# Kernel tuning notes

Hardware: AMD Instinct MI355X
Metric: run time of the kernel (lower is better)

Reference implementation:

```python
"""One inference step (DEPTH layers) of a hybrid causal decoder trunk serving a prompt group and a sample group.

Layer (pre-RMSNorm, plain residual adds):
  xn = rmsnorm(h)
  one combined input projection xn @ w_in -> [GLU pair for mixer A (2*C_A) | u,v for mixer B (2*C_B) | branch gates (2*D_MODEL)]
  mixer A (Conformer conv module): GLU -> causal depthwise conv (width 31) -> LayerNorm over channels -> swish -> pointwise C_A->D_MODEL
  mixer B (chunked gMLP spatial gating): gelu -> u, v halves; u * (W_s[h] LN(v) + b[h]) over 128-position chunks, W_s lower-triangular per head group; -> pointwise C_B->D_MODEL
  merge: sigmoid(gate_A) * y_A + sigmoid(gate_B) * y_B, then one output projection D_MODEL->D_MODEL
  h = h + merge
  channel mixer (ConvFFN): up-projection to [a | b] (2*D_FF), causal depthwise conv (width 3) on a, gelu(conv(a)) * b, down-projection
  h = h + ffn
Final RMSNorm.

Inputs:
  x_prompt        (BATCH, SEQ, D_MODEL)            positions 0..SEQ-1
  x_sample        (DEC_BATCH, DEC_SEQ, D_MODEL)    positions PAST_LEN..PAST_LEN+DEC_SEQ-1
  state_conv_a    (DEPTH, DEC_BATCH, CONV_A_W-1, C_A)   last 30 GLU rows (mixer A conv input)
  state_ffn_conv  (DEPTH, DEC_BATCH, CONV_F_W-1, D_FF)  last 2 up-projected gate rows (ConvFFN conv input)
  weights with leading DEPTH axis (final norm gain: (D_MODEL,))
Outputs (tuple):
  y_prompt              (BATCH, SEQ, D_MODEL)
  y_sample              (DEC_BATCH, DEC_SEQ, D_MODEL)
  new_conv_a_prompt     (DEPTH, BATCH, CONV_A_W-1, C_A)
  new_conv_a_sample     (DEPTH, DEC_BATCH, CONV_A_W-1, C_A)
  new_chunk_v_sample    (DEPTH, DEC_BATCH, DEC_SEQ, C_B)   normalised v rows of the chunk opened at PAST_LEN
  new_ffn_conv_prompt   (DEPTH, BATCH, CONV_F_W-1, D_FF)
  new_ffn_conv_sample   (DEPTH, DEC_BATCH, CONV_F_W-1, D_FF)
"""
import jax, jax.numpy as jnp
from jax import lax

D_MODEL = 1024
BATCH = 8
SEQ = 2048
DEPTH = 1
DEC_BATCH = 128
DEC_SEQ = 4

C_A = D_MODEL
C_B = D_MODEL
CONV_A_W = 31
CHUNK = 128
H_B = 8
HD_B = C_B // H_B
D_FF = ((8 * D_MODEL // 3 + 127) // 128) * 128
CONV_F_W = 3
EPS = 1e-6
N_IN = 2 * C_A + 2 * C_B + 2 * D_MODEL


def _rmsnorm(x, g):
    xf = x.astype(jnp.float32)
    y = xf * lax.rsqrt(jnp.mean(xf * xf, axis=-1, keepdims=True) + EPS)
    return (y * g.astype(jnp.float32)).astype(x.dtype)


def _layernorm(x, g, b):
    xf = x.astype(jnp.float32)
    mu = jnp.mean(xf, axis=-1, keepdims=True)
    xc = xf - mu
    var = jnp.mean(xc * xc, axis=-1, keepdims=True)
    y = xc * lax.rsqrt(var + EPS) * g.astype(jnp.float32) + b.astype(jnp.float32)
    return y.astype(x.dtype)


def _causal_dwconv(x_full, w, b):
    c = x_full.shape[-1]
    out = lax.conv_general_dilated(
        x_full, w[:, None, :].astype(x_full.dtype), window_strides=(1,), padding='VALID',
        dimension_numbers=('NWC', 'WIO', 'NWC'), feature_group_count=c)
    return out + b.astype(out.dtype)


def _chunk_spatial_mix(v, w_s, b_s):
    n, t, c = v.shape
    L = min(t, CHUNK)
    t_pad = -(-t // L) * L
    if t_pad != t:
        v = jnp.pad(v, ((0, 0), (0, t_pad - t), (0, 0)))
    nc = t_pad // L
    vh = v.reshape(n, nc, L, H_B, HD_B)
    mask = jnp.tril(jnp.ones((L, L), dtype=bool))
    w = jnp.where(mask[None], w_s[:, :L, :L], 0.0).astype(v.dtype)
    bias = jnp.transpose(b_s[:, :L])[None, None, :, :, None].astype(v.dtype)
    s = jnp.einsum('hts,ncshd->ncthd', w, vh) + bias
    return s.reshape(n, t_pad, c)[:, :t]


def _token_mixers(xn, conv_prev, w_in, dw_a, b_dw_a, ln_a_g, ln_a_b, w_a_out,
                  ln_b_g, ln_b_b, w_s, b_s, w_b_out, w_out):
    proj = xn @ w_in.astype(xn.dtype)
    pa, pb, pg = jnp.split(proj, [2 * C_A, 2 * C_A + 2 * C_B], axis=-1)
    a_val, a_gate = jnp.split(pa, 2, axis=-1)
    glu = a_val * jax.nn.sigmoid(a_gate)
    glu_full = jnp.concatenate([conv_prev.astype(glu.dtype), glu], axis=1)
    conv_new = glu_full[:, -(CONV_A_W - 1):]
    ca = _causal_dwconv(glu_full, dw_a, b_dw_a)
    y_a = jax.nn.silu(_layernorm(ca, ln_a_g, ln_a_b)) @ w_a_out.astype(xn.dtype)
    z = jax.nn.gelu(pb, approximate=False)
    u, v = jnp.split(z, 2, axis=-1)
    v_n = _layernorm(v, ln_b_g, ln_b_b)
    y_b = (u * _chunk_spatial_mix(v_n, w_s, b_s)) @ w_b_out.astype(xn.dtype)
    g_a, g_b = jnp.split(jax.nn.sigmoid(pg), 2, axis=-1)
    out = (g_a * y_a + g_b * y_b) @ w_out.astype(xn.dtype)
    return out, conv_new, v_n


def _conv_ffn(xn, ffn_prev, w_up, dw_f, b_dw_f, w_down):
    h = xn @ w_up.astype(xn.dtype)
    a, b = jnp.split(h, 2, axis=-1)
    a_full = jnp.concatenate([ffn_prev.astype(a.dtype), a], axis=1)
    ffn_new = a_full[:, -(CONV_F_W - 1):]
    ac = _causal_dwconv(a_full, dw_f, b_dw_f)
    return (jax.nn.gelu(ac, approximate=False) * b) @ w_down.astype(xn.dtype), ffn_new


def setup_inputs(seed: int = 0) -> dict:
    key = jax.random.key(seed)
    ks = jax.random.split(key, 24)
    f32 = jnp.float32
    nrm = lambda k, shape, s: jax.random.normal(k, shape, f32) * s
    return {
        "x_prompt": nrm(ks[0], (BATCH, SEQ, D_MODEL), 1.0),
        "x_sample": nrm(ks[1], (DEC_BATCH, DEC_SEQ, D_MODEL), 1.0),
        "state_conv_a": nrm(ks[2], (DEPTH, DEC_BATCH, CONV_A_W - 1, C_A), 0.5),
        "state_ffn_conv": nrm(ks[3], (DEPTH, DEC_BATCH, CONV_F_W - 1, D_FF), 1.0),
        "g_mix": 1.0 + nrm(ks[4], (DEPTH, D_MODEL), 0.02),
        "w_in": nrm(ks[5], (DEPTH, D_MODEL, N_IN), D_MODEL ** -0.5),
        "dw_a": nrm(ks[6], (DEPTH, CONV_A_W, C_A), CONV_A_W ** -0.5),
        "b_dw_a": nrm(ks[7], (DEPTH, C_A), 0.01),
        "ln_a_g": 1.0 + nrm(ks[8], (DEPTH, C_A), 0.02),
        "ln_a_b": nrm(ks[9], (DEPTH, C_A), 0.01),
        "w_a_out": nrm(ks[10], (DEPTH, C_A, D_MODEL), C_A ** -0.5),
        "ln_b_g": 1.0 + nrm(ks[11], (DEPTH, C_B), 0.02),
        "ln_b_b": nrm(ks[12], (DEPTH, C_B), 0.01),
        "w_s": nrm(ks[13], (DEPTH, H_B, CHUNK, CHUNK), CHUNK ** -0.5),
        "b_s": 1.0 + nrm(ks[14], (DEPTH, H_B, CHUNK), 0.01),
        "w_b_out": nrm(ks[15], (DEPTH, C_B, D_MODEL), C_B ** -0.5),
        "w_out": nrm(ks[16], (DEPTH, D_MODEL, D_MODEL), D_MODEL ** -0.5),
        "g_ffn": 1.0 + nrm(ks[17], (DEPTH, D_MODEL), 0.02),
        "w_up": nrm(ks[18], (DEPTH, D_MODEL, 2 * D_FF), D_MODEL ** -0.5),
        "dw_f": nrm(ks[19], (DEPTH, CONV_F_W, D_FF), CONV_F_W ** -0.5),
        "b_dw_f": nrm(ks[20], (DEPTH, D_FF), 0.01),
        "w_down": nrm(ks[21], (DEPTH, D_FF, D_MODEL), D_FF ** -0.5),
        "g_final": 1.0 + nrm(ks[22], (D_MODEL,), 0.02),
    }


def reference(x_prompt, x_sample, state_conv_a, state_ffn_conv, g_mix, w_in, dw_a, b_dw_a,
              ln_a_g, ln_a_b, w_a_out, ln_b_g, ln_b_b, w_s, b_s, w_b_out, w_out,
              g_ffn, w_up, dw_f, b_dw_f, w_down, g_final):
    hp, hs = x_prompt, x_sample
    nb = x_prompt.shape[0]
    conv_p_list, conv_s_list, v_s_list, ffn_p_list, ffn_s_list = [], [], [], [], []
    for l in range(DEPTH):
        mix_w = (w_in[l], dw_a[l], b_dw_a[l], ln_a_g[l], ln_a_b[l], w_a_out[l],
                 ln_b_g[l], ln_b_b[l], w_s[l], b_s[l], w_b_out[l], w_out[l])
        ffn_w = (w_up[l], dw_f[l], b_dw_f[l], w_down[l])
        zero_conv = jnp.zeros((nb, CONV_A_W - 1, C_A), hp.dtype)
        zero_ffn = jnp.zeros((nb, CONV_F_W - 1, D_FF), hp.dtype)
        mp, conv_p, _ = _token_mixers(_rmsnorm(hp, g_mix[l]), zero_conv, *mix_w)
        hp = hp + mp
        fp, ffn_p = _conv_ffn(_rmsnorm(hp, g_ffn[l]), zero_ffn, *ffn_w)
        hp = hp + fp
        ms, conv_s, v_s = _token_mixers(_rmsnorm(hs, g_mix[l]), state_conv_a[l], *mix_w)
        hs = hs + ms
        fs, ffn_s = _conv_ffn(_rmsnorm(hs, g_ffn[l]), state_ffn_conv[l], *ffn_w)
        hs = hs + fs
        conv_p_list.append(conv_p)
        conv_s_list.append(conv_s)
        v_s_list.append(v_s)
        ffn_p_list.append(ffn_p)
        ffn_s_list.append(ffn_s)
    y_prompt = _rmsnorm(hp, g_final)
    y_sample = _rmsnorm(hs, g_final)
    new_conv_a_prompt = jnp.stack(conv_p_list, axis=0)
    new_conv_a_sample = jnp.stack(conv_s_list, axis=0)
    new_chunk_v_sample = jnp.stack(v_s_list, axis=0)
    new_ffn_conv_prompt = jnp.stack(ffn_p_list, axis=0)
    new_ffn_conv_sample = jnp.stack(ffn_s_list, axis=0)
    return (y_prompt, y_sample, new_conv_a_prompt, new_conv_a_sample, new_chunk_v_sample,
            new_ffn_conv_prompt, new_ffn_conv_sample)
```

## Files before the change

### kernel.hip

```cpp
#include <hip/hip_runtime.h>
#include <hip/hip_cooperative_groups.h>
#include <cstdio>
#include <cstdint>
namespace cg = cooperative_groups;
namespace pg8 {
#define PG8_LAS __attribute__((address_space(3)))
typedef unsigned short bf16_t;
typedef short bf16x8 __attribute__((ext_vector_type(8)));
typedef float f32x4 __attribute__((ext_vector_type(4)));
typedef unsigned u32x4 __attribute__((ext_vector_type(4)));
constexpr int BM = 256, BK = 64, HALF = 128, HTB = HALF * BK * 2  , STAGE_BYTES = 8 * HTB, NXCD = 8, WGM = 8;

__host__ __device__ __forceinline__ int lds_byte(int r, int c) { const int st = (r >> 4) * 2 + (c >> 5), rr = r & 15, cc = c & 31, ob = rr * 64 + cc * 2; return st * 1024 + (ob ^ (((ob >> 9) & 1) << 5)); }
__host__ __device__ __forceinline__ void stage_rc(int b, int& R, int& C) { const int st = b / 1024, sb = b % 1024, swz = sb ^ (((sb >> 9) & 1) << 5); R = (st >> 1) * 16 + swz / 64; C = (st & 1) * 32 + (swz % 64) / 2; }
__host__ __device__ __forceinline__ int perm32(int rho) { const int n = rho >> 4, i = rho & 15; return 8 * (i >> 2) + 4 * n + (i & 3); }

struct Unit { int pm, pn; };
struct Gemm { const bf16_t* A; const bf16_t* Bt; int M, N, K, lda; };

struct StaticOrder {
    int nM, nN, nwg, G, c;
    __host__ __device__ void init(int M, int N, int G_, int c_) { nM = M / BM; nN = N / BM; nwg = nM * nN; G = G_; c = c_; }
    __host__ __device__ bool next(int i, Unit& u) const {
        const long L = (long)i * G + c; if (L >= nwg) return false;
// ... 306 lines not shown
#pragma unroll
        for (unsigned j = 0; j < 16; ++j) { const unsigned c = xb_ld(&bar[XB_XCNT(j)]); sum += c; cnt += (c > 0u) ? 1u : 0u; mine = (j == x) ? c : mine; }
        if (sum == G) break;
        __builtin_amdgcn_s_sleep(1);
        if ((++sp & 255u) == 0u) { if (xb_ld(&bar[XB_TMO])) break; if (sp > XB_SPIN_CAP) { atomicAdd(&bar[XB_TMO], 1u); break; } }
    }
    nloc = mine > 0u ? mine : 1u; nx = cnt > 0u ? cnt : 1u;
}

__device__ __forceinline__ void xcd_barrier(const XcdBarrier& b) {
    asm volatile("s_waitcnt vmcnt(0)" ::: "memory");
    __syncthreads();
    if (threadIdx.x == 0) {
        unsigned* bar = b.bar;
        __builtin_amdgcn_s_waitcnt(0);
        unsigned nloc = b.st[0], nx = b.st[1];
        if (nloc == 0u) { xcd_barrier_complete(bar, b.x, nloc, nx); b.st[0] = nloc; b.st[1] = nx; }
        const unsigned old = xb_add(&bar[XB_XSUB(b.x)], 1u);
        const unsigned gen = old / nloc;
        if (old + 1u == (gen + 1u) * nloc) {
            __builtin_amdgcn_fence(__ATOMIC_RELEASE, "agent");
            asm volatile("s_waitcnt vmcnt(0)" ::: "memory");
            const unsigned og = xb_add(&bar[XB_TOP], 1u);
            const unsigned tg = og / nx;
            if (og + 1u == (tg + 1u) * nx) xb_add(&bar[XB_TOPGEN], 1u);
            else XB_SPIN(xb_ld(&bar[XB_TOPGEN]) == tg, bar);
            __builtin_amdgcn_fence(__ATOMIC_ACQUIRE, "agent");
            xb_add(&bar[XB_XGEN(b.x)], 1u);
            asm volatile("s_waitcnt vmcnt(0)" ::: "memory");
        } else {
            XB_SPIN(xb_ld(&bar[XB_XGEN(b.x)]) == gen, bar);
            __builtin_amdgcn_fence(__ATOMIC_ACQUIRE, "agent");
            asm volatile("s_waitcnt vmcnt(0)" ::: "memory");
        }
    }
    __syncthreads();
}

__device__ __forceinline__ void p0_transpose_item(const float* W, int K, int N, bf16* WT, int mode, const float* kscale, LAS float* scr, int item, int lane) {
    const int nblk = N / 32, kb = item / nblk, nb = item % nblk, k0 = 64 * kb, n0 = 32 * nb;
#pragma unroll 8
    for (int i = 0; i < 32; ++i) { const int kk = 2 * i + (lane >> 5); float v = W[(size_t)(k0 + kk) * N + n0 + (lane & 31)]; if (kscale) v *= kscale[k0 + kk]; scr[kk * 33 + (lane & 31)] = v; }
    LDS_WAIT(); asm volatile("" ::: "memory");
    int n0m = n0;
    if (mode == 1 && n0 < 2048) { const int half = n0 >= 1024 ? 1 : 0, ch = n0 - 1024 * half; n0m = 256 * (ch >> 7) + 128 * half + (ch & 127); }
    const int c = lane & 7;
#pragma unroll
    for (int j = 0; j < 4; ++j) { const int n = (lane >> 3) + 8 * j; const LAS float* s = scr + (8 * c) * 33 + n;
        v4u o; o.x = pk2(s[0 * 33], s[1 * 33]); o.y = pk2(s[2 * 33], s[3 * 33]); o.z = pk2(s[4 * 33], s[5 * 33]); o.w = pk2(s[6 * 33], s[7 * 33]);
        *(v4u*)(WT + (size_t)(n0m + n) * K + k0 + 8 * c) = o; }
    LDS_WAIT(); asm volatile("" ::: "memory");
}
__device__ __forceinline__ void rms_row_to_bf16(const float* xrow, const float* g, bf16* orow, int lane) {
    const f32x4* xr = (const f32x4*)xrow + lane; const f32x4* gr = (const f32x4*)g + lane;
    f32x4 v[4]; float s = 0.f;
#pragma unroll
    for (int j = 0; j < 4; ++j) { v[j] = xr[64 * j]; s += (v[j].x * v[j].x + v[j].y * v[j].y) + (v[j].z * v[j].z + v[j].w * v[j].w); }
    const float rstd = 1.0f / sqrtf(wave_sum(s) * (1.f / DM) + EPS);
    unsigned long long* o8 = (unsigned long long*)orow + lane;
#pragma unroll
    for (int j = 0; j < 4; ++j) { const f32x4 gg = gr[64 * j]; o8[64 * j] = (unsigned long long)pk2(v[j].x * rstd * gg.x, v[j].y * rstd * gg.y) | ((unsigned long long)pk2(v[j].z * rstd * gg.z, v[j].w * rstd * gg.w) << 32); }
}
__device__ __forceinline__ void p0_prologue(const Frame& F0, const Args& a) {
    const Frame F = phase_frame(F0);
    unsigned char* ws = a.ws;
    LAS float* scr = (LAS float*)(F.lds + F.wave * 16384);
    const int gw = F.vcu * NWAVES + F.wave, NGW = F.G * NWAVES;
    constexpr int I_IN = (DM / 64) * (NIN / 32), I_SQ = (DM / 64) * (DM / 32), I_UP = (DM / 64) * (NUP / 32), I_DN = (DFF / 64) * (DM / 32);
    constexpr int NITEMS = I_IN + 3 * I_SQ + I_UP + I_DN;
    for (int it = gw; it < NITEMS; it += NGW) {
        int r = it;
        if (r < I_IN) { p0_transpose_item(a.in[5], DM, NIN, (bf16*)(ws + WS_WIN), 1, nullptr, scr, r, F.lane); continue; } r -= I_IN;
        if (r < I_SQ) { p0_transpose_item(a.in[10], DM, DM, (bf16*)(ws + WS_WA), 0, nullptr, scr, r, F.lane); continue; } r -= I_SQ;
        if (r < I_SQ) { p0_transpose_item(a.in[15], DM, DM, (bf16*)(ws + WS_WB), 0, nullptr, scr, r, F.lane); continue; } r -= I_SQ;
        if (r < I_SQ) { p0_transpose_item(a.in[16], DM, DM, (bf16*)(ws + WS_WO), 0, nullptr, scr, r, F.lane); continue; } r -= I_SQ;
        if (r < I_UP) { p0_transpose_item(a.in[18], DM, NUP, (bf16*)(ws + WS_WUP), 0, a.in[17], scr, r, F.lane); continue; } r -= I_UP;
        p0_transpose_item(a.in[21], DFF, DM, (bf16*)(ws + WS_WDN), 0, nullptr, scr, r, F.lane);
    }
    bf16* XN = (bf16*)(ws + WS_XN);
    for (int m = gw; m < MT; m += NGW) {
        const float* xr = m < MP ? a.in[0] + (size_t)m * DM : a.in[1] + (size_t)(m - MP) * DM;
        rms_row_to_bf16(xr, a.in[4], XN + (size_t)m * DM, F.lane);
    }
    float* ss = (float*)(ws + WS_SS1);
    for (int i = F.vcu * NTHR + F.tid; i < (int)(2 * WS_SS2 / 4); i += F.G * NTHR) ss[i] = 0.f;
    if (blockIdx.x == 0) { unsigned* bw = (unsigned*)(ws + WS_BAR); for (int i = F.tid; i < XCD_BAR_WORDS; i += NTHR) bw[i] = 0u; }
}

__device__ __forceinline__ void ln_silu_row(const LAS float* src, bf16* dst, const float* g, const float* bt, int lane) {
    f32x4 v[4]; float s = 0.f;
#pragma unroll
    for (int j = 0; j < 4; ++j) { v[j] = *(const LAS f32x4*)(src + 4 * lane + 256 * j); s += (v[j].x + v[j].y) + (v[j].z + v[j].w); }
    const float mean = wave_sum(s) * (1.f / DM); float s2 = 0.f;
#pragma unroll
    for (int j = 0; j < 4; ++j) { v[j] = v[j] - mean; s2 += (v[j].x * v[j].x + v[j].y * v[j].y) + (v[j].z * v[j].z + v[j].w * v[j].w); }
    const float rstd = 1.0f / sqrtf(wave_sum(s2) * (1.f / DM) + EPS);
#pragma unroll
    for (int j = 0; j < 4; ++j) { const f32x4 gg = *(const f32x4*)(g + 4 * lane + 256 * j), bb = *(const f32x4*)(bt + 4 * lane + 256 * j);
        f32x4 y = v[j] * rstd * gg + bb; y = (f32x4){y.x * sigmf(y.x), y.y * sigmf(y.y), y.z * sigmf(y.z), y.w * sigmf(y.w)};
        v2u w; w.x = pk2(y.x, y.y); w.y = pk2(y.z, y.w); *(v2u*)(dst + 4 * lane + 256 * j) = w; }
}
__device__ __forceinline__ void convA_prompt(const Frame& F0, const Args& a, const unsigned* G32, bf16* ACTA, size_t grow0, bool has_hist, float* capout) {
    const Frame F = phase_frame(F0);
    const int c0 = 2 * F.tid;
    LAS float* CB = (LAS float*)F.lds;
    const float* dw = a.in[6];
    f32x2 w[CAW];
#pragma unroll
    for (int k = 0; k < CAW; ++k) w[k] = *(const f32x2*)(dw + k * DM + c0);
    const f32x2 bias = *(const f32x2*)(a.in[7] + c0);
    f32x2 ring[32];
#pragma unroll
    for (int j = 0; j < 32; ++j) ring[j] = (f32x2){0.f, 0.f};
    if (has_hist) {
        const unsigned* hp = G32 + (grow0 - 30) * 512 + F.tid;
#pragma unroll
        for (int j = 0; j < 30; ++j) { const unsigned u = hp[(size_t)j * 512]; ring[2 + j] = (f32x2){blo(u), bhi(u)}; }
    }
    for (int base = 0; base < 64; base += 32) {
        const unsigned* gp = G32 + (grow0 + base) * 512 + F.tid;
#pragma unroll
        for (int jg = 0; jg < 32; jg += 8) {
            unsigned tmp[8];
#pragma unroll
            for (int jj = 0; jj < 8; ++jj) tmp[jj] = gp[(size_t)(jg + jj) * 512];
#pragma unroll
            for (int jj = 0; jj < 8; ++jj) {
                const int j = jg + jj;
                const f32x2 nv = (f32x2){blo(tmp[jj]), bhi(tmp[jj])};
                ring[j] = nv;
                f32x2 o = bias;
#pragma unroll
                for (int k = 0; k < CAW; ++k) o += ring[(j + k + 2) & 31] * w[k];
                *(LAS f32x2*)(CB + j * DM + c0) = o;
            }
            __builtin_amdgcn_sched_barrier(0);
        }
        if (capout && base == 32) {
#pragma unroll
            for (int j = 2; j < 32; ++j) *(f32x2*)(capout + (size_t)(j - 2) * DM + c0) = ring[j];
        }
        __syncthreads();
#pragma unroll 1
        for (int r = F.wave; r < 32; r += NWAVES) ln_silu_row(CB + r * DM, ACTA + (grow0 + base + r) * DM, a.in[8], a.in[9], F.lane);
        __syncthreads();
    }
}
__device__ __forceinline__ void convA_sample(const Frame& F0, const Args& a, const unsigned* G32, bf16* ACTA, int s, const float* hst, float* casout) {
    const Frame F = phase_frame(F0);
    const int c0 = 2 * F.tid;
    LAS float* CB = (LAS float*)F.lds;
    const float* dw = a.in[6];
    f32x2 w[CAW];
#pragma unroll
    for (int k = 0; k < CAW; ++k) w[k] = *(const f32x2*)(dw + k * DM + c0);
    const f32x2 bias = *(const f32x2*)(a.in[7] + c0);
    f32x2 o[4] = {bias, bias, bias, bias};
    const size_t grow0 = (size_t)MP + 4 * s;
#pragma unroll
    for (int i = 0; i < 34; ++i) {
        f32x2 x;
        if (i < 30) x = *(const f32x2*)(hst + i * DM + c0);
        else { const unsigned u = G32[(grow0 + (i - 30)) * 512 + F.tid]; x = (f32x2){blo(u), bhi(u)}; }
        if (i >= 4) *(f32x2*)(casout + (i - 4) * DM + c0) = x;
#pragma unroll
        for (int t = 0; t < 4; ++t) { const int k = i - t; if (k >= 0 && k < CAW) o[t] += x * w[k]; }
    }
#pragma unroll
    for (int t = 0; t < 4; ++t) *(LAS f32x2*)(CB + t * DM + c0) = o[t];
    __syncthreads();
    if (F.wave < 4) ln_silu_row(CB + F.wave * DM, ACTA + (grow0 + F.wave) * DM, a.in[8], a.in[9], F.lane);
    __syncthreads();
}

__device__ __forceinline__ void ln_stats16(const bf16* vrow, int lane, float (&x)[16], float& mean, float& rstd) {
    const v4u p = *(const v4u*)(vrow + 8 * lane), q = *(const v4u*)(vrow + 512 + 8 * lane);
    x[0] = blo(p.x); x[1] = bhi(p.x); x[2] = blo(p.y); x[3] = bhi(p.y); x[4] = blo(p.z); x[5] = bhi(p.z); x[6] = blo(p.w); x[7] = bhi(p.w);
    x[8] = blo(q.x); x[9] = bhi(q.x); x[10] = blo(q.y); x[11] = bhi(q.y); x[12] = blo(q.z); x[13] = bhi(q.z); x[14] = blo(q.w); x[15] = bhi(q.w);
    float s = 0.f;
#pragma unroll
    for (int i = 0; i < 16; ++i) s += x[i];
    mean = wave_sum(s) * (1.f / DM); float s2 = 0.f;
#pragma unroll
    for (int i = 0; i < 16; ++i) { const float d = x[i] - mean; s2 += d * d; }
    rstd = 1.0f / sqrtf(wave_sum(s2) * (1.f / DM) + EPS);
}
constexpr int VT_LD = 130, WT_LD = 136;
constexpr int MB_STAT = 0, MB_VT = 1024, MB_WT = MB_VT + 128 * VT_LD * 2 + 64;
static_assert(MB_WT % 16 == 0 && MB_WT + 128 * WT_LD * 2 <= 131072, "mixer-B LDS map");
__device__ __forceinline__ void mixB_prompt(const Frame& F0, const Args& a, bf16* UV, int ch, int hh) {
    const Frame F = phase_frame(F0);
    const size_t R0 = (size_t)ch * 128;
    LAS f32x2* STAT = (LAS f32x2*)(F.lds + MB_STAT);
    LAS unsigned char* VT = F.lds + MB_VT; LAS unsigned char* WT = F.lds + MB_WT;
    const float* lng = a.in[11]; const float* lnb = a.in[12]; const float* w_s = a.in[13]; const float* b_s = a.in[14];
    for (int i = 0; i < 16; ++i) { const int r = F.wave * 16 + i; float x[16], mean, rstd; ln_stats16(UV + (R0 + r) * 2048 + 1024, F.lane, x, mean, rstd); if (F.lane == 0) STAT[r] = (f32x2){mean, rstd}; }
    __syncthreads();
    const int lr = F.lane & 15, lq = F.lane >> 4;
    for (int hq = 0; hq < 4; ++hq) {
        const int h = hh * 4 + hq;
#pragma unroll
        for (int i = 0; i < 4; ++i) { const int idx = F.tid + NTHR * i, r = idx >> 4, cgp = idx & 15, c = h * 128 + cgp * 8;
            const v4u p = *(const v4u*)(UV + (R0 + r) * 2048 + 1024 + c); const f32x2 st = STAT[r];
            const f32x4 g0 = *(const f32x4*)(lng + c), g1 = *(const f32x4*)(lng + c + 4), b0 = *(const f32x4*)(lnb + c), b1 = *(const f32x4*)(lnb + c + 4);
            LAS unsigned* dst = (LAS unsigned*)(VT + (r * VT_LD + cgp * 8) * 2);
            dst[0] = pk2((blo(p.x) - st.x) * st.y * g0.x + b0.x, (bhi(p.x) - st.x) * st.y * g0.y + b0.y);
            dst[1] = pk2((blo(p.y) - st.x) * st.y * g0.z + b0.z, (bhi(p.y) - st.x) * st.y * g0.w + b0.w);
            dst[2] = pk2((blo(p.z) - st.x) * st.y * g1.x + b1.x, (bhi(p.z) - st.x) * st.y * g1.y + b1.y);
            dst[3] = pk2((blo(p.w) - st.x) * st.y * g1.z + b1.z, (bhi(p.w) - st.x) * st.y * g1.w + b1.w); }
#pragma unroll
        for (int i = 0; i < 8; ++i) { const int idx = F.tid + NTHR * i, t = idx >> 5, sg = idx & 31;
            const f32x4 wv = *(const f32x4*)(w_s + ((size_t)h * 128 + t) * 128 + sg * 4); const int s0 = sg * 4;
            v2u o; o.x = pk2(s0 <= t ? wv.x : 0.f, s0 + 1 <= t ? wv.y : 0.f); o.y = pk2(s0 + 2 <= t ? wv.z : 0.f, s0 + 3 <= t ? wv.w : 0.f);
            *(LAS v2u*)(WT + (t * WT_LD + s0) * 2) = o; }
        __syncthreads();
        bf16x8 af[4];
#pragma unroll
        for (int ks = 0; ks < 4; ++ks) {
#pragma unroll
            for (int kk = 0; kk < 8; ++kk) af[ks][kk] = (short)*(const LAS unsigned short*)(VT + ((32 * ks + 8 * lq + kk) * VT_LD + 16 * F.wave + lr) * 2);
        }
#pragma unroll
        for (int tb = 0; tb < 8; ++tb) {
            f32x4 acc = (f32x4){0.f, 0.f, 0.f, 0.f};
#pragma unroll
            for (int ks = 0; ks < 4; ++ks) {
                if (32 * ks <= 16 * tb + 15) {
                    const bf16x8 bfr = *(const LAS bf16x8*)(WT + ((16 * tb + lr) * WT_LD + 32 * ks + 8 * lq) * 2);
                    acc = __builtin_amdgcn_mfma_f32_16x16x32_bf16(af[ks], bfr, acc, 0, 0, 0);
                }
            }
            const int t = 16 * tb + lr, c = h * 128 + 16 * F.wave + 4 * lq;
            bf16* up = UV + (R0 + t) * 2048 + c;
            const v2u uu = *(const v2u*)up; const float bsv = b_s[h * 128 + t];
            v2u o; o.x = pk2(blo(uu.x) * (acc[0] + bsv), bhi(uu.x) * (acc[1] + bsv)); o.y = pk2(blo(uu.y) * (acc[2] + bsv), bhi(uu.y) * (acc[3] + bsv));
            *(v2u*)up = o;
        }
        __syncthreads();
    }
}
__device__ __forceinline__ void mixB_sample(const Frame& F0, const Args& a, bf16* UV, int s, float* out_vs) {
    const Frame F = phase_frame(F0);
    LAS float* SV = (LAS float*)F.lds;
    const float* lng = a.in[11]; const float* lnb = a.in[12]; const float* w_s = a.in[13]; const float* b_s = a.in[14];
    const size_t R0 = (size_t)MP + 4 * s;
    if (F.wave < 4) {
        const int t = F.wave; float x[16], mean, rstd; ln_stats16(UV + (R0 + t) * 2048 + 1024, F.lane, x, mean, rstd);
#pragma unroll
        for (int hf = 0; hf < 2; ++hf) { const int c = 512 * hf + 8 * F.lane;
#pragma unroll
            for (int q = 0; q < 2; ++q) { const f32x4 g = *(const f32x4*)(lng + c + 4 * q), b = *(const f32x4*)(lnb + c + 4 * q);
                const f32x4 xv = (f32x4){x[8 * hf + 4 * q], x[8 * hf + 4 * q + 1], x[8 * hf + 4 * q + 2], x[8 * hf + 4 * q + 3]};
                const f32x4 y = (xv - mean) * rstd * g + b;
                *(f32x4*)(out_vs + ((size_t)4 * s + t) * DM + c + 4 * q) = y; *(LAS f32x4*)(SV + t * DM + c + 4 * q) = y; } }
    }
    __syncthreads();
    const int c0 = 2 * F.tid, h = c0 >> 7;
#pragma unroll
    for (int t = 0; t < 4; ++t) {
        const float bsv = b_s[h * 128 + t]; float s0 = bsv, s1 = bsv;
#pragma unroll
        for (int sp = 0; sp <= t; ++sp) { const float wv = w_s[((size_t)h * 128 + t) * 128 + sp]; const f32x2 vv = *(const LAS f32x2*)(SV + sp * DM + c0); s0 += wv * vv.x; s1 += wv * vv.y; }
        unsigned* up = (unsigned*)(UV + (R0 + t) * 2048 + c0); const unsigned uu = *up;
        *up = pk2(blo(uu) * s0, bhi(uu) * s1);
    }
    __syncthreads();
}

__device__ __forceinline__ void unpack8(const v4u p, float (&x)[8]) { x[0] = blo(p.x); x[1] = bhi(p.x); x[2] = blo(p.y); x[3] = bhi(p.y); x[4] = blo(p.z); x[5] = bhi(p.z); x[6] = blo(p.w); x[7] = bhi(p.w); }
__device__ __forceinline__ void ld8f(const float* p, float (&x)[8]) { const f32x4 a = *(const f32x4*)p, b = *(const f32x4*)(p + 4); x[0] = a.x; x[1] = a.y; x[2] = a.z; x[3] = a.w; x[4] = b.x; x[5] = b.y; x[6] = b.z; x[7] = b.w; }
__device__ __forceinline__ void st8f(float* p, const float (&x)[8]) { *(f32x4*)p = (f32x4){x[0], x[1], x[2], x[3]}; *(f32x4*)(p + 4) = (f32x4){x[4], x[5], x[6], x[7]}; }
__device__ __forceinline__ void p6_ffn_act(const Frame& F0, const Args& a, float* out) {
    const Frame F = phase_frame(F0);
    bf16* AB = (bf16*)(a.ws + WS_AB);
    constexpr int NG = DFF / 8, RUN = 16, NPI = (MP / RUN) * NG, NSI = NBS * NG;
    const float* dwf = a.in[19]; const float* bdw = a.in[20]; const float* stf = a.in[3];
    for (int it = F.vcu * NTHR + F.tid; it < NPI + NSI; it += F.G * NTHR) {
        float a2[8], a1[8]; size_t row0; int nrows, c; float* fo = nullptr; int fofrom = 0;
        if (it < NPI) { const int run = it / NG, cgp = it - run * NG; c = cgp * 8; row0 = (size_t)run * RUN; nrows = RUN; const int t0 = (int)(row0 & (SEQ - 1));
            if (t0 > 0) { unpack8(*(const v4u*)(AB + (row0 - 2) * NUP + c), a2); unpack8(*(const v4u*)(AB + (row0 - 1) * NUP + c), a1); }
            else {
#pragma unroll
                for (int j = 0; j < 8; ++j) { a2[j] = 0.f; a1[j] = 0.f; } }
            if (t0 == SEQ - RUN) { fo = out + O_FP + (size_t)(row0 >> 11) * 2 * DFF + c; fofrom = RUN - 2; }
        } else { const int i2 = it - NPI, s = i2 / NG, cgp = i2 - s * NG; c = cgp * 8; row0 = (size_t)MP + 4 * s; nrows = 4;
            ld8f(stf + ((size_t)s * 2 + 0) * DFF + c, a2); ld8f(stf + ((size_t)s * 2 + 1) * DFF + c, a1);
            fo = out + O_FS + (size_t)s * 2 * DFF + c; fofrom = 2; }
        float w0[8], w1[8], w2[8], bs[8]; ld8f(dwf + c, w0); ld8f(dwf + DFF + c, w1); ld8f(dwf + 2 * DFF + c, w2); ld8f(bdw + c, bs);
        for (int i = 0; i < nrows; ++i) {
            bf16* ap = AB + (row0 + i) * NUP + c; float a0[8], bb[8]; unpack8(*(const v4u*)ap, a0); unpack8(*(const v4u*)(ap + DFF), bb);
            float o[8];
#pragma unroll
            for (int j = 0; j < 8; j += 2) { f32x2 cv = (f32x2){a2[j] * w0[j] + a1[j] * w1[j] + a0[j] * w2[j] + bs[j], a2[j + 1] * w0[j + 1] + a1[j + 1] * w1[j + 1] + a0[j + 1] * w2[j + 1] + bs[j + 1]};
                cv = pg8::gelu_pk(cv); o[j] = cv.x * bb[j]; o[j + 1] = cv.y * bb[j + 1]; }
            v4u w; w.x = pk2(o[0], o[1]); w.y = pk2(o[2], o[3]); w.z = pk2(o[4], o[5]); w.w = pk2(o[6], o[7]);
            *(v4u*)(ap + DFF) = w;
            if (fo && i >= fofrom) st8f(fo + (size_t)(i - fofrom) * DFF, a0);
#pragma unroll
            for (int j = 0; j < 8; ++j) { a2[j] = a1[j]; a1[j] = a0[j]; }
        }
    }
}

__global__ void __launch_bounds__(NTHR, 2) fwd_mega(Args a) {
    extern __shared__ __attribute__((aligned(16))) unsigned char lds_raw[];
    cg::grid_group grid = cg::this_grid();
    Frame F; F.lds = (LAS unsigned char*)lds_raw; F.tid = threadIdx.x; F.lane = F.tid & 63; F.wave = __builtin_amdgcn_readfirstlane(F.tid >> 6);
    F.G = gridDim.x; { const int bx = blockIdx.x; F.vcu = (F.G % 8 == 0) ? (bx % 8) * (F.G / 8) + bx / 8 : bx; }
    unsigned char* ws = a.ws; float* out = a.out;
    volatile LAS unsigned* bst = (volatile LAS unsigned*)(F.lds + 131072 + 64);
    if (F.tid < 2) bst[F.tid] = 0u;
    __syncthreads();
    bf16* XN = (bf16*)(ws + WS_XN); bf16* GLU = (bf16*)(ws + WS_GLU); bf16* UV = (bf16*)(ws + WS_UV); bf16* GG = (bf16*)(ws + WS_GG);
    bf16* MG = (bf16*)(ws + WS_MG); bf16* AB = (bf16*)(ws + WS_AB); bf16* ACTA = (bf16*)(out + O_Y);
    float* ss1 = (float*)(ws + WS_SS1); float* ss2 = (float*)(ws + WS_SS2);

    p0_prologue(F, a);
    grid.sync();
    const XcdBarrier bar = xcd_barrier_post((unsigned*)(ws + WS_BAR), bst);
    { pg8::Gemm g{XN, (const bf16*)(ws + WS_WIN), MT, NIN, DM, DM}; pg8::StaticOrder S; S.init(MT, NIN, F.G, (int)blockIdx.x);
      pg8::EpiG1 E{GLU, UV, GG};
      pg8::gemm_phase<pg8::EpiG1, pg8::StaticOrder, true, true>(F.lds, g, S, E); }
    xcd_barrier(bar);
    for (int u = F.vcu; u < 256; u += F.G) {
        mixB_prompt(F, a, UV, u >> 1, u & 1);
        { const int b = u >> 5, t0 = (u & 31) * 64; const bool last = (u & 31) == 31;
          convA_prompt(F, a, (const unsigned*)GLU, ACTA, (size_t)b * SEQ + t0, t0 > 0, last ? out + O_CAP + (size_t)b * 30 * DM : nullptr); }
        if (u < 128) convA_sample(F, a, (const unsigned*)GLU, ACTA, u, a.in[2] + (size_t)u * 30 * DM, out + O_CAS + (size_t)u * 30 * DM);
        else mixB_sample(F, a, UV, u - 128, out + O_VS);
    }
    xcd_barrier(bar);
    { pg8::Gemm g{ACTA, (const bf16*)(ws + WS_WA), MT, DM, DM, DM}; pg8::StaticOrder S; S.init(MT, DM, F.G, (int)blockIdx.x);
      pg8::EpiMerge<0> E{MG, GG};
      pg8::gemm_phase<pg8::EpiMerge<0>, pg8::StaticOrder, true, true>(F.lds, g, S, E); }
    { pg8::Gemm g{UV, (const bf16*)(ws + WS_WB), MT, DM, DM, 2048}; pg8::StaticOrder S; S.init(MT, DM, F.G, (int)blockIdx.x);
      pg8::EpiMerge<1> E{MG, GG};
      pg8::gemm_phase<pg8::EpiMerge<1>, pg8::StaticOrder, true, true>(F.lds, g, S, E); }
    xcd_barrier(bar);
    { pg8::Gemm g{MG, (const bf16*)(ws + WS_WO), MT, DM, DM, DM}; pg8::StaticOrder S; S.init(MT, DM, F.G, (int)blockIdx.x);
      pg8::EpiRes E{a.in[0], a.in[1], MP, out + O_Y, XN, ss1};
      pg8::gemm_phase<pg8::EpiRes, pg8::StaticOrder, true, true>(F.lds, g, S, E); }
    xcd_barrier(bar);
    { pg8::Gemm g{XN, (const bf16*)(ws + WS_WUP), MT, NUP, DM, DM}; pg8::StaticOrder S; S.init(MT, NUP, F.G, (int)blockIdx.x);
      pg8::EpiUp E{AB, ss1, NUP};
      pg8::gemm_phase<pg8::EpiUp, pg8::StaticOrder, true, true>(F.lds, g, S, E); }
    xcd_barrier(bar);
    p6_ffn_act(F, a, out);
    xcd_barrier(bar);
    { pg8::Gemm g{AB + DFF, (const bf16*)(ws + WS_WDN), MT, DM, DFF, NUP}; pg8::StaticOrder S; S.init(MT, DM, F.G, (int)blockIdx.x);
      pg8::EpiRes E{out + O_Y, out + O_Y + (size_t)MP * DM, MP, out + O_Y, nullptr, ss2};
      pg8::gemm_phase<pg8::EpiRes, pg8::StaticOrder, true, true>(F.lds, g, S, E); }
    xcd_barrier(bar);
    { const Frame F8 = phase_frame(F); const float* gf = a.in[22];
      for (int m = F8.vcu * NWAVES + F8.wave; m < MT; m += F.G * NWAVES) {
          f32x4* yr = (f32x4*)(out + O_Y + (size_t)m * DM) + F8.lane; const f32x4* gr = (const f32x4*)gf + F8.lane;
          const float rstd = 1.0f / sqrtf(ss2[m] * (1.f / DM) + EPS);
#pragma unroll
          for (int j = 0; j < 4; ++j) yr[64 * j] = yr[64 * j] * rstd * gr[64 * j]; } }
}

extern "C" void kernel_launch(void* const* d_in, const int* in_sizes, int n_in, void* d_out, int out_size, void* d_ws, size_t ws_size, hipStream_t stream) {
    static int grid = 0;
    if (grid == 0) {
        if (n_in != 23 || (size_t)out_size != O_END || ws_size < WS_END) { fprintf(stderr, "kernel_launch: unexpected shapes: n_in %d out %d ws %zu\n", n_in, out_size, ws_size); grid = -1; return; }
        int dev = 0, cus = 0, per_cu = 0;
        if (hipGetDevice(&dev) != hipSuccess || hipDeviceGetAttribute(&cus, hipDeviceAttributeMultiprocessorCount, dev) != hipSuccess) { grid = -1; return; }
        if (hipFuncSetAttribute((const void*)fwd_mega, hipFuncAttributeMaxDynamicSharedMemorySize, LDS_BYTES) != hipSuccess) { fprintf(stderr, "kernel_launch: hipFuncSetAttribute failed\n"); grid = -1; return; }
        if (hipOccupancyMaxActiveBlocksPerMultiprocessor(&per_cu, (const void*)fwd_mega, NTHR, LDS_BYTES) != hipSuccess || per_cu < 1) { fprintf(stderr, "kernel_launch: occupancy query says %d\n", per_cu); per_cu = 1; }
        (void)hipGetLastError();
        grid = cus * 1;
        fprintf(stderr, "kernel_launch: cus %d per_cu %d grid %d\n", cus, per_cu, grid);
    }
    if (grid < 0) return;
    Args a{};
    for (int i = 0; i < 23; ++i) a.in[i] = (const float*)d_in[i];
    a.out = (float*)d_out; a.ws = (unsigned char*)d_ws;
    void* args[] = {&a};
    hipError_t e = hipLaunchCooperativeKernel((const void*)fwd_mega, dim3(grid), dim3(NTHR), args, LDS_BYTES, stream);
    if (e != hipSuccess) fprintf(stderr, "kernel_launch: cooperative launch failed: %s (grid %d)\n", hipGetErrorString(e), grid);
}
```

Measured before the change: 1.083 ms.

## Split sample rows out of big GEMMs into a dedicated small-M MFMA path

The merge, output-projection and FFN down-projection GEMMs previously ran over all MT rows (prompt plus 512 sample rows) with 256x256 tiles. The sample rows are now handled by a wave-level 16x16 MFMA GEMM that reads operands straight from global memory, and the tiled GEMMs cover only the prompt rows MP. This avoids padding waste and tile imbalance from the small sample block and lets the sample work spread across many waves. The cost is that the small path has no LDS reuse, so it rereads weights per tile, and it updates row norms with atomics.

```diff
diff --git a/kernel.hip b/kernel.hip
--- a/kernel.hip
+++ b/kernel.hip
@@ -632,6 +632,57 @@
     }
 }
 
+
+struct SmallSrc { const bf16* A; int lda; const bf16* Bt; };
+template <int NSRC, class Epi>
+__device__ __forceinline__ void small_gemm(const Frame& F0, const SmallSrc (&src)[NSRC], int K, int N, const Epi& E) {
+    const Frame F = phase_frame(F0);
+    const int fr = F.lane & 15, fq = F.lane >> 4;
+    const int ntn = N / 16, ntiles = (MS / 16) * ntn;
+    for (int tile = F.vcu * NWAVES + F.wave; tile < ntiles; tile += F.G * NWAVES) {
+        const int tm = tile / ntn, tn = tile - tm * ntn;
+        f32x4 acc[NSRC];
+#pragma unroll
+        for (int sidx = 0; sidx < NSRC; ++sidx) {
+            const bf16* ap = src[sidx].A + (size_t)(16 * tm + fr) * src[sidx].lda + 8 * fq;
+            const bf16* bp = src[sidx].Bt + (size_t)(16 * tn + fr) * K + 8 * fq;
+            f32x4 c = (f32x4){0.f, 0.f, 0.f, 0.f};
+#pragma unroll 1
+            for (int k = 0; k < K; k += 256) {
+                bf16x8 af[8], bfm[8];
+#pragma unroll
+                for (int i = 0; i < 8; ++i) { af[i] = *(const bf16x8*)(ap + k + 32 * i); bfm[i] = *(const bf16x8*)(bp + k + 32 * i); }
+#pragma unroll
+                for (int i = 0; i < 8; ++i) c = __builtin_amdgcn_mfma_f32_16x16x32_bf16(bfm[i], af[i], c, 0, 0, 0);
+            }
+            acc[sidx] = c;
+        }
+        E(acc, 16 * tm + fr, 16 * tn + 4 * fq, fq);
+    }
+}
+struct SEpiMerge {
+    bf16* MG; const bf16* GG;
+    __device__ __forceinline__ void operator()(const f32x4 (&acc)[2], int r, int c, int fq) const {
+        const size_t row = (size_t)MP + r;
+        const v2u ga = *(const v2u*)(GG + row * 2048 + c), gb = *(const v2u*)(GG + row * 2048 + 1024 + c);
+        v2u o; o.x = pk2(blo(ga.x) * acc[0][0] + blo(gb.x) * acc[1][0], bhi(ga.x) * acc[0][1] + bhi(gb.x) * acc[1][1]);
+        o.y = pk2(blo(ga.y) * acc[0][2] + blo(gb.y) * acc[1][2], bhi(ga.y) * acc[0][3] + bhi(gb.y) * acc[1][3]);
+        *(v2u*)(MG + row * DM + c) = o;
+    }
+};
+struct SEpiRes {
+    const float* R; float* Y; bf16* YB; float* ss;
+    __device__ __forceinline__ void operator()(const f32x4 (&acc)[1], int r, int c, int fq) const {
+        const size_t off = (size_t)r * DM + c;
+        const f32x4 h = *(const f32x4*)(R + off) + acc[0];
+        *(f32x4*)(Y + off) = h;
+        if (YB) { v2u w; w.x = pk2(h[0], h[1]); w.y = pk2(h[2], h[3]); *(v2u*)(YB + off) = w; }
+        float sq = (h[0] * h[0] + h[1] * h[1]) + (h[2] * h[2] + h[3] * h[3]);
+        sq += __shfl_xor(sq, 16); sq += __shfl_xor(sq, 32);
+        if (fq == 0) atomicAdd(ss + r, sq);
+    }
+};
+
 __global__ void __launch_bounds__(NTHR, 2) fwd_mega(Args a) {
     extern __shared__ __attribute__((aligned(16))) unsigned char lds_raw[];
     cg::grid_group grid = cg::this_grid();
@@ -660,14 +711,18 @@
         else mixB_sample(F, a, UV, u - 128, out + O_VS);
     }
     xcd_barrier(bar);
-    { pg8::Gemm g{ACTA, (const bf16*)(ws + WS_WA), MT, DM, DM, DM}; pg8::StaticOrder S; S.init(MT, DM, F.G, (int)blockIdx.x);
+    { const SmallSrc src[2] = {{ACTA + (size_t)MP * DM, DM, (const bf16*)(ws + WS_WA)}, {UV + (size_t)MP * 2048, 2048, (const bf16*)(ws + WS_WB)}};
+      SEpiMerge E{MG, GG}; small_gemm<2, SEpiMerge>(F, src, DM, DM, E); }
+    { pg8::Gemm g{ACTA, (const bf16*)(ws + WS_WA), MP, DM, DM, DM}; pg8::StaticOrder S; S.init(MP, DM, F.G, (int)blockIdx.x);
       pg8::EpiMerge<0> E{MG, GG};
       pg8::gemm_phase<pg8::EpiMerge<0>, pg8::StaticOrder, true, true>(F.lds, g, S, E); }
-    { pg8::Gemm g{UV, (const bf16*)(ws + WS_WB), MT, DM, DM, 2048}; pg8::StaticOrder S; S.init(MT, DM, F.G, (int)blockIdx.x);
+    { pg8::Gemm g{UV, (const bf16*)(ws + WS_WB), MP, DM, DM, 2048}; pg8::StaticOrder S; S.init(MP, DM, F.G, (int)blockIdx.x);
       pg8::EpiMerge<1> E{MG, GG};
       pg8::gemm_phase<pg8::EpiMerge<1>, pg8::StaticOrder, true, true>(F.lds, g, S, E); }
     xcd_barrier(bar);
-    { pg8::Gemm g{MG, (const bf16*)(ws + WS_WO), MT, DM, DM, DM}; pg8::StaticOrder S; S.init(MT, DM, F.G, (int)blockIdx.x);
+    { const SmallSrc src[1] = {{MG + (size_t)MP * DM, DM, (const bf16*)(ws + WS_WO)}};
+      SEpiRes E{a.in[1], out + O_Y + (size_t)MP * DM, XN + (size_t)MP * DM, ss1 + MP}; small_gemm<1, SEpiRes>(F, src, DM, DM, E); }
+    { pg8::Gemm g{MG, (const bf16*)(ws + WS_WO), MP, DM, DM, DM}; pg8::StaticOrder S; S.init(MP, DM, F.G, (int)blockIdx.x);
       pg8::EpiRes E{a.in[0], a.in[1], MP, out + O_Y, XN, ss1};
       pg8::gemm_phase<pg8::EpiRes, pg8::StaticOrder, true, true>(F.lds, g, S, E); }
     xcd_barrier(bar);
@@ -677,7 +732,9 @@
     xcd_barrier(bar);
     p6_ffn_act(F, a, out);
     xcd_barrier(bar);
-    { pg8::Gemm g{AB + DFF, (const bf16*)(ws + WS_WDN), MT, DM, DFF, NUP}; pg8::StaticOrder S; S.init(MT, DM, F.G, (int)blockIdx.x);
+    { const SmallSrc src[1] = {{AB + (size_t)MP * NUP + DFF, NUP, (const bf16*)(ws + WS_WDN)}};
+      SEpiRes E{out + O_Y + (size_t)MP * DM, out + O_Y + (size_t)MP * DM, nullptr, ss2 + MP}; small_gemm<1, SEpiRes>(F, src, DFF, DM, E); }
+    { pg8::Gemm g{AB + DFF, (const bf16*)(ws + WS_WDN), MP, DM, DFF, NUP}; pg8::StaticOrder S; S.init(MP, DM, F.G, (int)blockIdx.x);
       pg8::EpiRes E{out + O_Y, out + O_Y + (size_t)MP * DM, MP, out + O_Y, nullptr, ss2};
       pg8::gemm_phase<pg8::EpiRes, pg8::StaticOrder, true, true>(F.lds, g, S, E); }
     xcd_barrier(bar);
```

Result: faster. 1.017 ms (-6.1%).
